# Kernel tuning notes

Measured on AMD Instinct MI355X. Metric: run time of the kernel, lower is better.

## Reference

```python
import math
import jax, jax.numpy as jnp
from jax import lax

D_MODEL = 2048
BATCH = 2
SEQ = 16384
DEPTH = 1
DEC_BATCH = 32
DEC_SEQ = 64
PAST_LEN = 1024

CHUNK = 64
N_META = 16
Q_BLOCK = 128
GLA_HEADS = 4
GLA_DK = D_MODEL // (2 * GLA_HEADS)
GLA_DV = D_MODEL // GLA_HEADS
GATE_RANK = 16
GLA_TAU = 16.0
DIFF_HEADS = 8
DIFF_DQK = D_MODEL // (2 * DIFF_HEADS)
DIFF_DV = 2 * DIFF_DQK
ROPE_DIM = DIFF_DQK // 4
ROPE_THETA = 500000.0
D_FF = 4 * D_MODEL
EPS = 1e-6
SPLIT_SIZES = (GLA_HEADS * GLA_DK, GLA_HEADS * GLA_DK, GLA_HEADS * GLA_DV, GATE_RANK, GLA_HEADS * GLA_DV,
               2 * DIFF_HEADS * DIFF_DQK, 2 * DIFF_HEADS * DIFF_DQK, DIFF_HEADS * DIFF_DV, D_MODEL, D_MODEL)
IN_COLS = sum(SPLIT_SIZES)


def rmsnorm(x, g):
    xf = x.astype(jnp.float32)
    y = xf * lax.rsqrt(jnp.mean(jnp.square(xf), axis=-1, keepdims=True) + EPS)
    return (y * g.astype(jnp.float32)).astype(x.dtype)


def rope(x, pos):
    half = ROPE_DIM // 2
    inv_freq = jnp.power(ROPE_THETA, -jnp.arange(0, ROPE_DIM, 2, dtype=jnp.float32) / ROPE_DIM)
    ang = pos[:, None] * inv_freq[None, :]
    cos = jnp.cos(ang)[:, None, None, :]
    sin = jnp.sin(ang)[:, None, None, :]
    xf = x.astype(jnp.float32)
    x1 = xf[..., :half]
    x2 = xf[..., half:ROPE_DIM]
    out = jnp.concatenate([x1 * cos - x2 * sin, x2 * cos + x1 * sin, xf[..., ROPE_DIM:]], axis=-1)
    return out.astype(x.dtype)


def in_projection(u, lp):
    B, T = u.shape[:2]
    z = u @ lp['w_in']
    parts = []
    off = 0
    for size in SPLIT_SIZES:
        parts.append(z[..., off:off + size])
        off += size
    gq, gk, gv, alow, r, dq, dk, dv, ga, gb = parts
    gq = gq.reshape(B, T, GLA_HEADS, GLA_DK) * (GLA_DK ** -0.5)
    gk = gk.reshape(B, T, GLA_HEADS, GLA_DK)
    gv = gv.reshape(B, T, GLA_HEADS, GLA_DV)
    log_a = jax.nn.log_sigmoid((alow @ lp['w_gla_a2'] + lp['b_gla_a']).astype(jnp.float32)) / GLA_TAU
    log_a = log_a.reshape(B, T, GLA_HEADS, GLA_DK)
    dq = dq.reshape(B, T, DIFF_HEADS, 2, DIFF_DQK)
    dk = dk.reshape(B, T, DIFF_HEADS, 2, DIFF_DQK)
    dv = dv.reshape(B, T, DIFF_HEADS, DIFF_DV)
    return gq, gk, gv, log_a, r, dq, dk, dv, ga, gb


def gla_chunk(S, q, k, v, log_a):
    T = q.shape[1]
    b = jnp.cumsum(log_a, axis=1)
    qf = q.astype(jnp.float32)
    kf = k.astype(jnp.float32)
    vf = v.astype(jnp.float32)
    Sf = S.astype(jnp.float32)
    inter = jnp.einsum('bthc,bhcv->bthv', qf * jnp.exp(b), Sf)
    causal = jnp.tril(jnp.ones((T, T), dtype=bool))[None, :, :, None, None]
    rel = jnp.where(causal, b[:, :, None] - b[:, None], -jnp.inf)
    scores = jnp.einsum('bthc,bshc,btshc->bhts', qf, kf, jnp.exp(rel))
    intra = jnp.einsum('bhts,bshv->bthv', scores, vf)
    b_last = b[:, -1]
    k_dec = kf * jnp.exp(b_last[:, None] - b)
    S_new = jnp.exp(b_last)[..., None] * Sf + jnp.einsum('bshc,bshv->bhcv', k_dec, vf)
    return (inter + intra).astype(v.dtype), S_new.astype(S.dtype)


def diff_lambda(lp, lam_init):
    f = jnp.float32
    return (jnp.exp(jnp.sum(lp['diff_lq1'].astype(f) * lp['diff_lk1'].astype(f)))
            - jnp.exp(jnp.sum(lp['diff_lq2'].astype(f) * lp['diff_lk2'].astype(f))) + lam_init)


def diff_attend(q, k, v, mask, lam):
    s = jnp.einsum('bqhmd,bkhmd->bhmqk', q, k).astype(jnp.float32) * (DIFF_DQK ** -0.5)
    s = jnp.where(mask, s, -jnp.inf)
    p = jax.nn.softmax(s, axis=-1)
    pd = p[:, :, 0] - lam * p[:, :, 1]
    return jnp.einsum('bhqk,bkhv->bqhv', pd.astype(v.dtype), v)


def merge_and_ffn(x, o_gla, r, o_diff, ga, gb, lp, lam_init):
    B, T = x.shape[:2]
    a = rmsnorm(o_gla, lp['gla_norm']).reshape(B, T, GLA_HEADS * GLA_DV) * jax.nn.silu(r)
    d = (rmsnorm(o_diff, lp['diff_norm']) * (1.0 - lam_init)).reshape(B, T, DIFF_HEADS * DIFF_DV)
    mix = jax.nn.sigmoid(ga) * (a @ lp['w_br_gla']) + jax.nn.sigmoid(gb) * (d @ lp['w_br_diff'])
    h = x + rmsnorm(mix @ lp['w_o'], lp['norm_mix_post'])
    m = jnp.square(jax.nn.relu(rmsnorm(h, lp['norm_ffn_pre']) @ lp['w_ff1'])) @ lp['w_ff2']
    return h + rmsnorm(m, lp['norm_ffn_post'])


def prompt_layer(x, lp, lam_init):
    Bp, L = x.shape[:2]
    n_real = L - N_META
    u = rmsnorm(x, lp['norm_mix_pre'])
    gq, gk, gv, log_a, r, dq, dk, dv, ga, gb = in_projection(u, lp)
    S0 = jnp.zeros((Bp, GLA_HEADS, GLA_DK, GLA_DV), dtype=x.dtype)
    o_meta, S = gla_chunk(S0, gq[:, :N_META], gk[:, :N_META], gv[:, :N_META], log_a[:, :N_META])

    def to_chunks(t):
        return jnp.moveaxis(t[:, N_META:].reshape((Bp, n_real // CHUNK, CHUNK) + t.shape[2:]), 1, 0)

    def step(S_c, xs):
        o, S_n = gla_chunk(S_c, *xs)
        return S_n, o

    S_fin, o_real = lax.scan(step, S, (to_chunks(gq), to_chunks(gk), to_chunks(gv), to_chunks(log_a)))
    o_real = jnp.moveaxis(o_real, 0, 1).reshape(Bp, n_real, GLA_HEADS, GLA_DV)
    o_gla = jnp.concatenate([o_meta, o_real], axis=1)
    pos = jnp.arange(L, dtype=jnp.float32)
    dq = rope(dq, pos)
    dk = rope(dk, pos)
    lam = diff_lambda(lp, lam_init)
    o_dmeta = diff_attend(dq[:, :N_META], dk[:, :N_META], dv[:, :N_META],
                          jnp.ones((N_META, N_META), dtype=bool), lam)
    key_chunk = jnp.concatenate([-jnp.ones((N_META,), jnp.int32), jnp.arange(n_real, dtype=jnp.int32) // CHUNK])
    n_blk = n_real // Q_BLOCK
    q_blocks = jnp.moveaxis(dq[:, N_META:].reshape(Bp, n_blk, Q_BLOCK, DIFF_HEADS, 2, DIFF_DQK), 1, 0)

    def attend_block(args):
        qb, i = args
        q_chunk = (i * Q_BLOCK + jnp.arange(Q_BLOCK, dtype=jnp.int32)) // CHUNK
        mask = key_chunk[None, :] <= q_chunk[:, None]
        return diff_attend(qb, dk, dv, mask, lam)

    o_dreal = lax.map(attend_block, (q_blocks, jnp.arange(n_blk, dtype=jnp.int32)))
    o_dreal = jnp.moveaxis(o_dreal, 0, 1).reshape(Bp, n_real, DIFF_HEADS, DIFF_DV)
    o_diff = jnp.concatenate([o_dmeta, o_dreal], axis=1)
    y = merge_and_ffn(x, o_gla, r, o_diff, ga, gb, lp, lam_init)
    return y, dk, dv, S_fin


def sample_layer(x, cache_k_l, cache_v_l, state_l, lp, lam_init):
    T = x.shape[1]
    P = cache_k_l.shape[1]
    u = rmsnorm(x, lp['norm_mix_pre'])
    gq, gk, gv, log_a, r, dq, dk, dv, ga, gb = in_projection(u, lp)
    o_gla, S_new = gla_chunk(state_l, gq, gk, gv, log_a)
    pos = jnp.arange(T, dtype=jnp.float32) + P
    dq = rope(dq, pos)
    dk = rope(dk, pos)
    lam = diff_lambda(lp, lam_init)
    k_all = jnp.concatenate([cache_k_l.astype(dk.dtype), dk], axis=1)
    v_all = jnp.concatenate([cache_v_l.astype(dv.dtype), dv], axis=1)
    o_diff = diff_attend(dq, k_all, v_all, jnp.ones((T, P + T), dtype=bool), lam)
    y = merge_and_ffn(x, o_gla, r, o_diff, ga, gb, lp, lam_init)
    return y, dk, dv, S_new


def setup_inputs(seed: int = 0) -> dict:
    key = jax.random.key(seed)
    ks = jax.random.split(key, 24)
    f32 = jnp.float32

    def nrm(k, shape, scale=1.0):
        return jax.random.normal(k, shape, f32) * scale

    def gain(k, n):
        return 1.0 + 0.02 * jax.random.normal(k, (DEPTH, n), f32)

    return {
        'x_prompt': nrm(ks[0], (BATCH, SEQ, D_MODEL)),
        'x_sample': nrm(ks[1], (DEC_BATCH, DEC_SEQ, D_MODEL)),
        'cache_k': nrm(ks[2], (DEPTH, DEC_BATCH, PAST_LEN, DIFF_HEADS, 2, DIFF_DQK)),
        'cache_v': nrm(ks[3], (DEPTH, DEC_BATCH, PAST_LEN, DIFF_HEADS, DIFF_DV)),
        'state_gla': nrm(ks[4], (DEPTH, DEC_BATCH, GLA_HEADS, GLA_DK, GLA_DV), 0.5),
        'meta': nrm(ks[5], (N_META, D_MODEL)),
        'norm_mix_pre': gain(ks[6], D_MODEL),
        'w_in': nrm(ks[7], (DEPTH, D_MODEL, IN_COLS), D_MODEL ** -0.5),
        'w_gla_a2': nrm(ks[8], (DEPTH, GATE_RANK, GLA_HEADS * GLA_DK), GATE_RANK ** -0.5),
        'b_gla_a': nrm(ks[9], (DEPTH, GLA_HEADS * GLA_DK), 0.1),
        'gla_norm': gain(ks[10], GLA_DV),
        'diff_lq1': nrm(ks[11], (DEPTH, DIFF_DQK), 0.1),
        'diff_lk1': nrm(ks[12], (DEPTH, DIFF_DQK), 0.1),
        'diff_lq2': nrm(ks[13], (DEPTH, DIFF_DQK), 0.1),
        'diff_lk2': nrm(ks[14], (DEPTH, DIFF_DQK), 0.1),
        'diff_norm': gain(ks[15], DIFF_DV),
        'w_br_gla': nrm(ks[16], (DEPTH, GLA_HEADS * GLA_DV, D_MODEL), (GLA_HEADS * GLA_DV) ** -0.5),
        'w_br_diff': nrm(ks[17], (DEPTH, DIFF_HEADS * DIFF_DV, D_MODEL), (DIFF_HEADS * DIFF_DV) ** -0.5),
        'w_o': nrm(ks[18], (DEPTH, D_MODEL, D_MODEL), D_MODEL ** -0.5),
        'norm_mix_post': gain(ks[19], D_MODEL),
        'norm_ffn_pre': gain(ks[20], D_MODEL),
        'w_ff1': nrm(ks[21], (DEPTH, D_MODEL, D_FF), D_MODEL ** -0.5),
        'w_ff2': nrm(ks[22], (DEPTH, D_FF, D_MODEL), D_FF ** -0.5),
        'norm_ffn_post': gain(ks[23], D_MODEL),
    }


def reference(x_prompt, x_sample, cache_k, cache_v, state_gla, meta, norm_mix_pre, w_in, w_gla_a2,
              b_gla_a, gla_norm, diff_lq1, diff_lk1, diff_lq2, diff_lk2, diff_norm, w_br_gla, w_br_diff,
              w_o, norm_mix_post, norm_ffn_pre, w_ff1, w_ff2, norm_ffn_post):
    Bp = x_prompt.shape[0]
    hp = jnp.concatenate([jnp.broadcast_to(meta[None].astype(x_prompt.dtype), (Bp, N_META, D_MODEL)),
                          x_prompt], axis=1)
    hs = x_sample
    kp_list, vp_list, sp_list, ks_list, vs_list, ss_list = [], [], [], [], [], []
    for l in range(DEPTH):
        lp = {
# ... rest of the reference not shown
```

## Files before the change

kernel.hip:

```cpp
#include <hip/hip_runtime.h>
#include <cstdio>
#include <cstdint>

#define GAS __attribute__((address_space(1)))
#define LAS __attribute__((address_space(3)))
typedef unsigned short bf16_t;
typedef short bf16x8 __attribute__((ext_vector_type(8)));
typedef short s16x4 __attribute__((ext_vector_type(4)));
typedef float f32x4 __attribute__((ext_vector_type(4)));
typedef float f32x2 __attribute__((ext_vector_type(2)));
typedef float f32x16 __attribute__((ext_vector_type(16)));
typedef unsigned u32x4 __attribute__((ext_vector_type(4)));
typedef unsigned u32x2 __attribute__((ext_vector_type(2)));
typedef GAS unsigned gu32;

__device__ __forceinline__ unsigned cvt_pk_bf16(float lo, float hi) { unsigned r; asm volatile("v_cvt_pk_bf16_f32 %0, %1, %2" : "=v"(r) : "v"(lo), "v"(hi)); return r; }
__device__ __forceinline__ float bf_lo(unsigned w) { return __uint_as_float(w << 16); }
__device__ __forceinline__ float bf_hi(unsigned w) { return __uint_as_float(w & 0xffff0000u); }
__device__ __forceinline__ float bf2f(bf16_t b) { return __uint_as_float(((unsigned)b) << 16); }
__device__ __forceinline__ unsigned f2bf(float f) { unsigned u = __float_as_uint(f); return (u + 0x7fffu + ((u >> 16) & 1u)) >> 16; }
__device__ __forceinline__ int lane_id() { int l; asm volatile("v_mbcnt_lo_u32_b32 %0, -1, 0\n\tv_mbcnt_hi_u32_b32 %0, -1, %0" : "=v"(l) :: "memory"); return l; }
__device__ __forceinline__ float xor1(float v) { return __int_as_float(__builtin_amdgcn_update_dpp(0, __float_as_int(v), 0xB1, 0xf, 0xf, false)); }
__device__ __forceinline__ float sigmoidf_(float x) { return __builtin_amdgcn_rcpf(1.0f + __expf(-x)); }

constexpr int DM = 2048, NBATCH = 2, SEQ = 16384, NMETA = 16, LP = SEQ + NMETA;
constexpr int BS = 16640, PADR = 240;
constexpr int NSMP = 32, TSMP = 64, PAST = 1024;
constexpr int SR0 = NBATCH * BS;
constexpr int TP = SR0 + NSMP * TSMP;
constexpr int NCHUNK = TP / 64;
constexpr int DFF = 8192;
constexpr float EPS = 1e-6f;
constexpr int N1 = 12544;

constexpr size_t O_YP = 0, O_YS = 67108864, O_KP = 71303168, O_VP = 138477568, O_SP = 205651968, O_KS = 206700544, O_VS = 210894848, O_SS = 215089152, O_END = 231866368;

__host__ __device__ __forceinline__ int v_img_off(int key, int col) { const int sg = (key & 3) + 4 * ((key >> 4) & 1) + 8 * ((key >> 2) & 3);
    return ((col >> 5) * 32 + sg) * 64 + ((((col >> 4) & 1) ^ ((sg >> 2) & 1)) * 32) + (col & 15) * 2; }

namespace pg8 {
constexpr int BM = 256, BK = 64, HALF = 128, HTB = HALF * BK * 2, STAGE_BYTES = 8 * HTB, NXCD = 8;
__host__ __device__ __forceinline__ int lds_byte(int r, int c) { const int st = (r >> 4) * 2 + (c >> 5), rr = r & 15, cc = c & 31, ob = rr * 64 + cc * 2; return st * 1024 + (ob ^ (((ob >> 9) & 1) << 5)); }
__host__ __device__ __forceinline__ void stage_rc(int b, int& R, int& C) { const int st = b / 1024, sb = b % 1024, swz = sb ^ (((sb >> 9) & 1) << 5); R = (st >> 1) * 16 + swz / 64; C = (st & 1) * 32 + (swz % 64) / 2; }
__host__ __device__ __forceinline__ int perm32(int rho) { const int n = rho >> 4, i = rho & 15; return 8 * (i >> 2) + 4 * n + (i & 3); }

struct Unit { int pm, pn, sub; };
__host__ __device__ __forceinline__ size_t b_img_off(int n, int k, int K) { const int r = n & 255, rl = r & 127, g = rl & 31, R = (rl & ~31) + 16 * ((g >> 2) & 1) + 4 * (g >> 3) + (g & 3);
    return (size_t)(n >> 8) * 256 * K * 2 + (size_t)((k >> 6) * 2 + (r >> 7)) * 16384 + lds_byte(R, k & 63); }

__device__ __forceinline__ bool tile_of(long L, int nM, int nN, Unit& u, const int WGM, const bool rev = false) {
    const int nwg = nM * nN; if (L >= nwg) return false;
    int wgid = (int)L; { const int q = nwg / NXCD, r = nwg % NXCD, xcd = wgid % NXCD; int off = wgid / NXCD; if (rev) off = q + (xcd < r ? 1 : 0) - 1 - off;
      wgid = (xcd < r ? xcd * (q + 1) : r * (q + 1) + (xcd - r) * q) + off; }
    const int nig = WGM * nN, gid = wgid / nig, fm = gid * WGM, gsz = (nM - fm) < WGM ? (nM - fm) : WGM;
    u.pm = fm + ((wgid % nig) % gsz); u.pn = (wgid % nig) / gsz; u.sub = 0; return true;
}
struct StaticOrder {
    const bf16_t* A; const bf16_t* Bt; int nM, nN, G, c, K, wgm; bool rev = false;
    __device__ __forceinline__ bool next(int i, Unit& u) const { return tile_of((long)i * G + c, nM, nN, u, wgm, rev); }
    __device__ __forceinline__ void addr(const Unit& u, const char*& a, const char*& b) const { a = (const char*)A + (size_t)u.pm * 256 * K * 2; b = (const char*)Bt + (size_t)u.pn * 256 * K * 2; }
};

template <class Epi, class Sched>
__device__ __forceinline__ void gemm_phase(LAS unsigned char* lds, const int K, const Sched& S, const Epi& E, const int wid) {
    const int lane = lane_id(), tid = wid * 64 + lane, wr = wid >> 2, wc = wid & 3, fr = lane & 15, fq = lane >> 4;
    const int nt = K / BK;
    unsigned voffA[2], voffB[2];
#pragma unroll
    for (int i = 0; i < 2; ++i) { int R, C; stage_rc(tid * 16 + i * 8192, R, C); const int Rb = Epi::PERM ? ((R & ~31) + perm32(R & 31)) : R;
        voffA[i] = (unsigned)(R * K + C) * 2u; voffB[i] = (unsigned)(tid * 16 + i * 8192); (void)Rb; }
    static_assert(Epi::PERM, "the image-major B copies carry the PERM row order");
    const size_t kstepB = 32768, hstepB = 16384;
    const size_t kstep = (size_t)(BK * 2);
    const size_t hstep = (size_t)HALF * K * 2;
    const unsigned ldsw = (unsigned)wid * 1024u;
    const int aoff = lds_byte(wr * 64 + fr, fq * 8), boff = lds_byte(wc * 32 + fr, fq * 8);
#define PG8_SA(b, h) (((b) * 2 + (h)) * HTB)
#define PG8_SB(b, h) ((4 + (b) * 2 + (h)) * HTB)
#define PG8_STAGE(bufoff, gbase, voff) do { _Pragma("unroll") for (int _i = 0; _i < 2; ++_i) \
        __builtin_amdgcn_global_load_lds((const unsigned*)((const char*)(gbase) + (voff)[_i]), (LAS unsigned*)(lds + (bufoff) + ldsw + _i * 8192), 16, 0, 0); } while (0)
#define PG8_LDA(dst, b, h) do { _Pragma("unroll") for (int m = 0; m < 4; ++m) _Pragma("unroll") for (int k = 0; k < 2; ++k) dst[m][k] = *(const LAS bf16x8*)(lds + PG8_SA(b, h) + aoff + m * 2048 + k * 1024); } while (0)
#define PG8_LDB(dst, b, h) do { _Pragma("unroll") for (int n = 0; n < 2; ++n) _Pragma("unroll") for (int k = 0; k < 2; ++k) dst[n][k] = *(const LAS bf16x8*)(lds + PG8_SB(b, h) + boff + n * 2048 + k * 1024); } while (0)
#define PG8_MMA(ai, bj, At, Bt) do { __builtin_amdgcn_s_setprio(1); _Pragma("unroll") for (int m = 0; m < 4; ++m) _Pragma("unroll") for (int n = 0; n < 2; ++n) _Pragma("unroll") for (int k = 0; k < 2; ++k) \
        acc[ai][bj][m][n] = __builtin_amdgcn_mfma_f32_16x16x32_bf16(Bt[n][k], At[m][k], acc[ai][bj][m][n], 0, 0, 0); __builtin_amdgcn_s_setprio(0); } while (0)
#define PG8_WAIT_V(n) asm volatile("s_waitcnt vmcnt(" #n ")" ::: "memory")
#define PG8_WAIT_L(n) asm volatile("s_waitcnt lgkmcnt(" #n ")" ::: "memory")
#define PG8_BAR __builtin_amdgcn_s_barrier()
#define PG8_SCHED __builtin_amdgcn_sched_barrier(0)
    Unit cur, nxt; int ui = 0;
    if (!S.next(0, cur)) return;
    f32x4 acc[2][2][4][2];
#pragma unroll
    for (int a = 0; a < 2; ++a)
#pragma unroll
        for (int b = 0; b < 2; ++b)
#pragma unroll
            for (int m = 0; m < 4; ++m)
#pragma unroll
                for (int n = 0; n < 2; ++n) acc[a][b][m][n] = (f32x4){0.f, 0.f, 0.f, 0.f};
    bf16x8 At[4][2], B0[2][2], B1[2][2];
    const char* cA; const char* cB; S.addr(cur, cA, cB);
    PG8_STAGE(PG8_SB(0, 0), cB, voffB); PG8_STAGE(PG8_SB(0, 1), cB + hstepB, voffB); PG8_STAGE(PG8_SA(0, 0), cA, voffA); PG8_STAGE(PG8_SA(0, 1), cA + hstep, voffA);
    if (wr == 1) PG8_BAR;
    PG8_WAIT_V(2); PG8_BAR;
    PG8_STAGE(PG8_SB(1, 0), cB + kstepB, voffB); PG8_STAGE(PG8_SA(1, 0), cA + kstep, voffA); PG8_STAGE(PG8_SB(1, 1), cB + hstepB + kstepB, voffB);
    PG8_WAIT_V(6); PG8_BAR;
    for (;;) {
// ... 1077 lines not shown
}
__device__ __forceinline__ long row_kv(int row, bool& sample) {
    if (row >= SR0) { sample = true; return row - SR0; }
    sample = false; const int b = row / BS, ri = row - b * BS; return ri >= PADR ? (long)b * LP + (ri - PADR) : -1;
}
__device__ __forceinline__ const float* row_x(const Frame& F, int row, float*& y) {
    if (row >= SR0) { y = outp() + O_YS + (size_t)(row - SR0) * DM; return inp(1) + (size_t)(row - SR0) * DM; }
    const int b = row / BS, ri = row - b * BS;
    if (ri >= 256) { y = outp() + O_YP + ((size_t)b * SEQ + (ri - 256)) * DM; return inp(0) + ((size_t)b * SEQ + (ri - 256)) * DM; }
    y = nullptr; if (ri >= PADR) return inp(5) + (size_t)(ri - PADR) * DM; return nullptr;
}

__device__ __forceinline__ void transpose_item(const float* W, int ldw, int K, int c0, int ncv, int k0, bf16_t* WT, int n0, LAS float* scr, int lane) {
    const int n4 = 4 * (lane & 7);
#pragma unroll
    for (int i = 0; i < 8; ++i) { const int kk = (lane >> 3) + 8 * i;
        const f32x4 v = n4 < ncv ? *(const f32x4*)(W + (size_t)(k0 + kk) * ldw + c0 + n4) : (f32x4){0.f, 0.f, 0.f, 0.f};
        LAS float* d = scr + kk * 33 + n4; d[0] = v[0]; d[1] = v[1]; d[2] = v[2]; d[3] = v[3]; }
    LDS_WAIT(); asm volatile("" ::: "memory");
    const int c = lane & 7;
#pragma unroll
    for (int j = 0; j < 4; ++j) { const int n = (lane >> 3) + 8 * j; const LAS float* s = scr + (8 * c) * 33 + n;
        u32x4 o; o.x = cvt_pk_bf16(s[0 * 33], s[1 * 33]); o.y = cvt_pk_bf16(s[2 * 33], s[3 * 33]); o.z = cvt_pk_bf16(s[4 * 33], s[5 * 33]); o.w = cvt_pk_bf16(s[6 * 33], s[7 * 33]);
        *(GAS u32x4*)((GAS char*)WT + pg8::b_img_off(n0 + n, k0 + 8 * c, K)) = o; }
    LDS_WAIT(); asm volatile("" ::: "memory");
}
__device__ __forceinline__ int w1_src_col(int n) {
    if (n < 4096) return n;
    if (n < 10240) return n + 2064;
    if (n < 12288) return n - 6128;
    if (n < 12304) return n - 8192;
    return -1;
}
__device__ __forceinline__ void rms_row_to_bf16(const float* xrow, const float* g, bf16_t* orow, int lane) {
    GAS unsigned long long* o8 = (GAS unsigned long long*)orow + lane;
    if (!xrow) {
#pragma unroll
        for (int j = 0; j < 8; ++j) o8[64 * j] = 0ull;
        return; }
    const GAS f32x4* xr = (const GAS f32x4*)xrow + lane; const GAS f32x4* gr = (const GAS f32x4*)g + lane;
    f32x4 v[8]; float s = 0.f;
#pragma unroll
    for (int j = 0; j < 8; ++j) { v[j] = xr[64 * j]; s += (v[j].x * v[j].x + v[j].y * v[j].y) + (v[j].z * v[j].z + v[j].w * v[j].w); }
    const float rs = 1.0f / sqrtf(wave_sum(s) * (1.f / DM) + EPS);
#pragma unroll
    for (int j = 0; j < 8; ++j) { const f32x4 gg = gr[64 * j];
        o8[64 * j] = (unsigned long long)cvt_pk_bf16(v[j].x * rs * gg.x, v[j].y * rs * gg.y) | ((unsigned long long)cvt_pk_bf16(v[j].z * rs * gg.z, v[j].w * rs * gg.w) << 32); }
}
constexpr int CV_WG = 32 * 128, CV_SQ = 32 * 64, CV_F1 = 32 * 256, CV_F2 = 128 * 64, CV_TOTAL = CV_WG + 3 * CV_SQ + CV_F1 + CV_F2;
static_assert(CV_TOTAL % 32 == 0, "conv items");
__device__ __forceinline__ void conv_item(Frame& F, int r, LAS float* scr) {
    const float* W; int ldw, K, c0, k0, n0; size_t wt;
    if (r < CV_WG) { const int kb = r / 128, nb = r % 128; W = inp(7); ldw = 16400; K = DM; c0 = 12304 + nb * 32; k0 = kb * 64; wt = WS_WGATE; n0 = nb * 32; }
    else if (r < CV_WG + 3 * CV_SQ) { r -= CV_WG; const int which = r / CV_SQ; r -= which * CV_SQ; const int kb = r / 64, nb = r % 64;
        W = which == 0 ? inp(16) : (which == 1 ? inp(17) : inp(18)); ldw = DM; K = DM; c0 = nb * 32; k0 = kb * 64; wt = which == 0 ? WS_WBRG : (which == 1 ? WS_WBRD : WS_WO); n0 = nb * 32; }
    else if (r < CV_WG + 3 * CV_SQ + CV_F1) { r -= CV_WG + 3 * CV_SQ; const int kb = r / 256, nb = r % 256; W = inp(21); ldw = DFF; K = DM; c0 = nb * 32; k0 = kb * 64; wt = WS_WFF1; n0 = nb * 32; }
    else { r -= CV_WG + 3 * CV_SQ + CV_F1; const int kb = r / 64, nb = r % 64; W = inp(22); ldw = DM; K = DFF; c0 = nb * 32; k0 = kb * 64; wt = WS_WFF2; n0 = nb * 32; }
    transpose_item(W, ldw, K, c0, 32, k0, (bf16_t*)(wsp() + wt), n0, scr, LANE);
}
__device__ __forceinline__ void p0_prologue(Frame& F) {
    LAS float* scr = (LAS float*)(F.lds + RING_OFF + F.wave * 16384);
    const float* w_in = inp(7);
    constexpr int I_W1 = 32 * (N1 / 32);
    for (int it = F.gw; it < I_W1; it += F.NGW) {
        const int kb = it / (N1 / 32), nb = it % (N1 / 32), n0 = nb * 32; const int sc = w1_src_col(n0);
        const int ncv = sc < 0 ? 0 : (n0 == 12288 ? 16 : 32);
        transpose_item(w_in, 16400, DM, sc < 0 ? 0 : sc, ncv, kb * 64, (bf16_t*)(wsp() + WS_W1G), n0, scr, LANE); }
    { float2* tab = (float2*)(wsp() + WS_ROPE);
      for (int i = blockIdx.x * 512 + TID; i < LP * 16; i += F.G * 512) { const int pos = i >> 4, k = i & 15;
          const float invf = powf(500000.0f, -(float)(2 * k) / 32.0f); const float ang = (float)pos * invf; float sn, cs; sincosf(ang, &sn, &cs); tab[i] = make_float2(cs, sn); } }
    { bf16_t* U = (bf16_t*)(outp() + O_YP);
      for (int m = F.gw; m < TP; m += F.NGW) { float* y; const float* x = row_x(F, m, y); rms_row_to_bf16(x, inp(6), U + (size_t)m * DM, LANE); } }
}

struct EpiP1 {
    static constexpr bool PERM = true;
    unsigned char* ws; float* out;
    __device__ __forceinline__ bool operator()(f32x4 (&acc)[2][2][4][2], const pg8::Unit& u, int wr, int wc, int fr, int fq) const {
        const int pn = u.pn; const int row0 = u.pm * 256 + wr * 64 + fr;
        if (pn == 48) {
            if (wc == 0 && fq < 2) { float* A = (float*)(ws + WS_ALOW);
#pragma unroll
                for (int ai = 0; ai < 2; ++ai)
#pragma unroll
                    for (int m = 0; m < 4; ++m) { float* ap = A + (size_t)(row0 + ai * 128 + m * 16) * 16 + 8 * fq; *(f32x4*)ap = acc[ai][0][m][0]; *(f32x4*)(ap + 4) = acc[ai][0][m][1]; } }
            return false; }
        if (pn < 8) {
            const float sc = pn < 4 ? 0.0625f : 1.0f; bf16_t* base = (bf16_t*)(ws + WS_GQK) + (pn < 4 ? (size_t)0 : (size_t)TP * 1024); const int h = pn & 3;
#pragma unroll
            for (int ai = 0; ai < 2; ++ai)
#pragma unroll
                for (int m = 0; m < 4; ++m) { const int row = row0 + ai * 128 + m * 16; bf16_t* rp = base + ((size_t)((row >> 6) * 4 + h) * 64 + (row & 63)) * 256 + wc * 32 + 8 * fq;
#pragma unroll
                    for (int bj = 0; bj < 2; ++bj) { const f32x4 v0 = acc[ai][bj][m][0] * sc, v1 = acc[ai][bj][m][1] * sc;
                        *(u32x4*)(rp + bj * 128) = (u32x4){cvt_pk_bf16(v0[0], v0[1]), cvt_pk_bf16(v0[2], v0[3]), cvt_pk_bf16(v1[0], v1[1]), cvt_pk_bf16(v1[2], v1[3])}; } }
            return false; }
        const bool rope = (pn >= 16 && pn < 32) && wc == 0;
        const bool f32o = (pn >= 24 && pn < 40);
        bf16_t* base; int c0; size_t rpitch = DM, bjs = 128;
        if (pn < 16) { base = (bf16_t*)(ws + WS_GV); c0 = (pn - 8) * 256; }
        else if (pn < 24) { base = (bf16_t*)(ws + WS_DQ); c0 = (pn - 16) * 256; }
        else if (pn < 32) { base = (bf16_t*)(ws + WS_KB) + (size_t)(pn - 24) * 2 * TP * 128; c0 = (pn - 24) * 256; rpitch = 128; bjs = (size_t)TP * 128; }
        else if (pn < 40) { base = (bf16_t*)(ws + WS_VB) + (size_t)(pn - 32) * TP * 256; c0 = (pn - 32) * 256; rpitch = 256; }
        else { base = (bf16_t*)(ws + WS_RB); c0 = (pn - 40) * 256; }
        const bool silu = pn >= 40;
// ... 331 lines not shown
          ss += __shfl_xor(ss, 1); ss += __shfl_xor(ss, 2); ss += __shfl_xor(ss, 4); ss += __shfl_xor(ss, 8); ss += __shfl_xor(ss, 16);
          const float rs = 0.8f / sqrtf(ss * (1.f / 256.f) + EPS);
          u32x4 w;
          w[0] = cvt_pk_bf16(bf_lo(ov[j][0]) * rs * g0[0], bf_hi(ov[j][0]) * rs * g0[1]);
          w[1] = cvt_pk_bf16(bf_lo(ov[j][1]) * rs * g0[2], bf_hi(ov[j][1]) * rs * g0[3]);
          w[2] = cvt_pk_bf16(bf_lo(ov[j][2]) * rs * g1[0], bf_hi(ov[j][2]) * rs * g1[1]);
          w[3] = cvt_pk_bf16(bf_lo(ov[j][3]) * rs * g1[2], bf_hi(ov[j][3]) * rs * g1[3]);
          op[64 * j] = w; } }
}

#define OPAQUE(p) asm volatile("" : "+v"(p))
template <int MODE> struct EpiGate {
    static constexpr bool PERM = true;
    u32x4* st0; const u32x4* st1; bf16_t* O;
    __device__ __forceinline__ bool operator()(f32x4 (&acc)[2][2][4][2], const pg8::Unit& u, int wr, int wc, int fr, int fq) const {
        int tid = (wr * 4 + wc) * 64 + lane_id(); OPAQUE(tid);
        const size_t tb = (size_t)(u.pm * 8 + u.pn) * 8192 + tid;
        u32x4* p0 = st0 + tb; const u32x4* p1 = st1 + tb;
        bf16_t* op = O + (size_t)(u.pm * 256 + wr * 64 + (tid & 15)) * DM + u.pn * 256 + wc * 32 + 8 * ((tid >> 4) & 3);
        constexpr int PD = 4;
        const u32x4* l1 = p1; const u32x4* l0 = p0; u32x4 rb[PD], qb[PD];
        if (MODE != 0) {
#pragma unroll
            for (int k = 0; k < PD; ++k) { rb[k] = *l1; if (MODE == 2) qb[k] = *l0; l1 += 512; l0 += 512; OPAQUE(l1); OPAQUE(l0); }
            __builtin_amdgcn_sched_barrier(0); }
#pragma unroll
        for (int g = 0; g < 16; ++g) { const int ai = g >> 3, bj = (g >> 2) & 1, m = g & 3; const f32x4 x = acc[ai][bj][m][0], y = acc[ai][bj][m][1];
            if (MODE == 0) { *p0 = (u32x4){cvt_pk_bf16(sigmoidf_(x[0]), sigmoidf_(x[1])), cvt_pk_bf16(sigmoidf_(x[2]), sigmoidf_(x[3])), cvt_pk_bf16(sigmoidf_(y[0]), sigmoidf_(y[1])), cvt_pk_bf16(sigmoidf_(y[2]), sigmoidf_(y[3]))}; }
            else { const u32x4 r = rb[g % PD]; const u32x4 q = MODE == 2 ? qb[g % PD] : r;
                if (g + PD < 16) { rb[g % PD] = *l1; if (MODE == 2) qb[g % PD] = *l0; l1 += 512; l0 += 512; OPAQUE(l1); OPAQUE(l0); }
                const f32x4 v0 = x * (f32x4){bf_lo(r[0]), bf_hi(r[0]), bf_lo(r[1]), bf_hi(r[1])}, v1 = y * (f32x4){bf_lo(r[2]), bf_hi(r[2]), bf_lo(r[3]), bf_hi(r[3])};
                if (MODE == 1) { *p0 = (u32x4){cvt_pk_bf16(v0[0], v0[1]), cvt_pk_bf16(v0[2], v0[3]), cvt_pk_bf16(v1[0], v1[1]), cvt_pk_bf16(v1[2], v1[3])}; }
                else { const f32x4 w0 = v0 + (f32x4){bf_lo(q[0]), bf_hi(q[0]), bf_lo(q[1]), bf_hi(q[1])}, w1 = v1 + (f32x4){bf_lo(q[2]), bf_hi(q[2]), bf_lo(q[3]), bf_hi(q[3])};
                    *(u32x4*)(op + (size_t)(ai * 128 + m * 16) * DM + bj * 128) = (u32x4){cvt_pk_bf16(w0[0], w0[1]), cvt_pk_bf16(w0[2], w0[3]), cvt_pk_bf16(w1[0], w1[1]), cvt_pk_bf16(w1[2], w1[3])}; } }
            p0 += 512; OPAQUE(p0); __builtin_amdgcn_sched_barrier(0); }
        return false;
    }
};
template <int ACT> struct EpiBf16 {
    static constexpr bool PERM = true;
    bf16_t* O; int ldc;
    __device__ __forceinline__ bool operator()(f32x4 (&acc)[2][2][4][2], const pg8::Unit& u, int wr, int wc, int fr, int fq) const {
        const int row0 = u.pm * 256 + wr * 64 + fr, col0 = u.pn * 256 + wc * 32 + 8 * fq;
#pragma unroll
        for (int ai = 0; ai < 2; ++ai)
#pragma unroll
            for (int m = 0; m < 4; ++m) { bf16_t* rowp = O + (size_t)(row0 + ai * 128 + m * 16) * ldc + col0;
#pragma unroll
                for (int bj = 0; bj < 2; ++bj) { f32x4 v0 = acc[ai][bj][m][0], v1 = acc[ai][bj][m][1];
                    if (ACT == 1) {
#pragma unroll
                        for (int j = 0; j < 4; ++j) { const float a = fmaxf(v0[j], 0.f), b = fmaxf(v1[j], 0.f); v0[j] = a * a; v1[j] = b * b; } }
                    *(u32x4*)(rowp + bj * 128) = (u32x4){cvt_pk_bf16(v0[0], v0[1]), cvt_pk_bf16(v0[2], v0[3]), cvt_pk_bf16(v1[0], v1[1]), cvt_pk_bf16(v1[2], v1[3])}; } }
        return false;
    }
};

__device__ __forceinline__ void p7_row(Frame& F, int m) {
    const int lane = LANE; float* y; const float* x = row_x(F, m, y);
    bf16_t* u2 = (bf16_t*)(wsp() + WS_GV) + (size_t)m * DM;
    if (!y) { rms_row_to_bf16(nullptr, nullptr, u2, lane); return; }
    const bf16_t* t = (const bf16_t*)(wsp() + WS_GQK) + (size_t)m * DM;
    const GAS f32x4* xr = (const GAS f32x4*)x + lane; const GAS u32x2* tr = (const GAS u32x2*)t + lane;
    f32x4 tv[8]; float s = 0.f;
#pragma unroll
    for (int j = 0; j < 8; ++j) { const u32x2 w = tr[64 * j]; tv[j] = (f32x4){bf_lo(w[0]), bf_hi(w[0]), bf_lo(w[1]), bf_hi(w[1])}; s += (tv[j].x * tv[j].x + tv[j].y * tv[j].y) + (tv[j].z * tv[j].z + tv[j].w * tv[j].w); }
    const float rs = 1.0f / sqrtf(wave_sum(s) * (1.f / DM) + EPS);
    const GAS f32x4* g1 = (const GAS f32x4*)inp(19) + lane; float s2 = 0.f;
#pragma unroll
    for (int j = 0; j < 8; ++j) { const f32x4 hv = xr[64 * j] + tv[j] * rs * g1[64 * j]; tv[j] = hv; s2 += (hv.x * hv.x + hv.y * hv.y) + (hv.z * hv.z + hv.w * hv.w); }
    const float rs2 = 1.0f / sqrtf(wave_sum(s2) * (1.f / DM) + EPS);
    GAS f32x4* yr = (GAS f32x4*)y + lane; const GAS f32x4* g2 = (const GAS f32x4*)inp(20) + lane; GAS unsigned long long* o8 = (GAS unsigned long long*)u2 + lane;
#pragma unroll
    for (int j = 0; j < 8; ++j) { yr[64 * j] = tv[j]; const f32x4 gg = g2[64 * j];
        o8[64 * j] = (unsigned long long)cvt_pk_bf16(tv[j].x * rs2 * gg.x, tv[j].y * rs2 * gg.y) | ((unsigned long long)cvt_pk_bf16(tv[j].z * rs2 * gg.z, tv[j].w * rs2 * gg.w) << 32); }
}
__device__ __forceinline__ void p10_row(Frame& F, int m) {
    const int lane = LANE; float* y; (void)row_x(F, m, y); if (!y) return;
    const bf16_t* t = (const bf16_t*)(wsp() + WS_GQK) + (size_t)m * DM; const GAS u32x2* tr = (const GAS u32x2*)t + lane;
    f32x4 tv[8]; float s = 0.f;
#pragma unroll
    for (int j = 0; j < 8; ++j) { const u32x2 w = tr[64 * j]; tv[j] = (f32x4){bf_lo(w[0]), bf_hi(w[0]), bf_lo(w[1]), bf_hi(w[1])}; s += (tv[j].x * tv[j].x + tv[j].y * tv[j].y) + (tv[j].z * tv[j].z + tv[j].w * tv[j].w); }
    const float rs = 1.0f / sqrtf(wave_sum(s) * (1.f / DM) + EPS);
    GAS f32x4* yr = (GAS f32x4*)y + lane; const GAS f32x4* g = (const GAS f32x4*)inp(23) + lane;
#pragma unroll
    for (int j = 0; j < 8; ++j) yr[64 * j] = yr[64 * j] + tv[j] * rs * g[64 * j];
}
#ifndef PH_MASK
#define PH_MASK 0x7ff
#endif
#ifndef MK_N_LAUNCHES
#define MK_N_LAUNCHES 1
#endif
constexpr int N_PHASES = 11;
constexpr int WGM_P1 = 4, WGM_P5 = 4, WGM_P6 = 4, WGM_P8 = 4, WGM_P9 = 4;
__global__ void __launch_bounds__(512, 2) fwd(Args args) {
    extern __shared__ __attribute__((aligned(16))) unsigned char lds[];
    Frame F;
    F.lds = (LAS unsigned char*)lds; F.MISC = (volatile LAS unsigned*)(F.lds + MISC_OFF);
    F.wave = __builtin_amdgcn_readfirstlane((int)threadIdx.x >> 6);
    F.G = gridDim.x; F.gw = blockIdx.x * 8 + F.wave; F.NGW = F.G * 8;
    for (int u = (int)threadIdx.x; u < (LDS_BYTES - RING_BYTES) / 4; u += 512) ((LAS unsigned*)(F.lds + RING_BYTES))[u] = 0u;
    __syncthreads();
    if (MK_N_LAUNCHES == 1) (void)xcd_barrier_post((unsigned*)(((gu32*)wsp()) + CW_BAR), F.MISC + 8, F.wave);
    const int lo = args.ph_lo, hi = args.ph_hi;
#define IN(k) (lo <= (k) && (k) < hi)
#define SEAM(k) do { if (IN(k) && IN((k) + 1)) { XcdBarrier bar_; bar_.bar = (unsigned*)(((gu32*)wsp()) + CW_BAR); bar_.x = xb_xcc_id(); bar_.st = F.MISC + 8; bar_.wave = F.wave; xcd_barrier(bar_); } } while (0)
    if (((PH_MASK >> 0) & 1) && IN(0)) { p0_prologue(F); } SEAM(0);
    if (((PH_MASK >> 1) & 1) && IN(1)) {
        pg8::StaticOrder S{(const bf16_t*)(outp() + O_YP), (const bf16_t*)(wsp() + WS_W1G), TP / 256, N1 / 256, F.G, (int)blockIdx.x, DM, WGM_P1};
        EpiP1 E{wsp(), outp()};
        pg8::gemm_phase<EpiP1, pg8::StaticOrder>(F.lds + RING_OFF, DM, S, E, F.wave);
    } SEAM(1);
    if (((PH_MASK >> 2) & 1) && IN(2)) {
        for (int un = blockIdx.x; un < NCHUNK * 4; un += F.G) { const int g = un >> 2, h = un & 3;
            if (g < 520 && (g % 260) < 3) continue;
            p2_unit(F, g, h); }
    } SEAM(2);
    if (((PH_MASK >> 3) & 1) && IN(3)) { p3_run(F); } SEAM(3);
    if (((PH_MASK >> 4) & 1) && IN(4)) { for (int m = F.gw; m < TP; m += F.NGW) p4_row(F, m); } SEAM(4);
    if (((PH_MASK >> 5) & 1) && IN(5)) {
        const bf16_t* U = (const bf16_t*)(outp() + O_YP);
        u32x4* sga = (u32x4*)(wsp() + WS_KB); u32x4* sgb = (u32x4*)(wsp() + WS_VB); u32x4* sp = (u32x4*)(wsp() + WS_GQK);
        { pg8::StaticOrder S{U, (const bf16_t*)(wsp() + WS_WGATE), TP / 256, 8, F.G, (int)blockIdx.x, DM, WGM_P5}; EpiGate<0> E{sga, sga, nullptr}; pg8::gemm_phase<EpiGate<0>, pg8::StaticOrder>(F.lds + RING_OFF, DM, S, E, F.wave); }
        { pg8::StaticOrder S{U, (const bf16_t*)(wsp() + WS_WGATE) + (size_t)2048 * DM, TP / 256, 8, F.G, (int)blockIdx.x, DM, WGM_P5}; EpiGate<0> E{sgb, sgb, nullptr}; pg8::gemm_phase<EpiGate<0>, pg8::StaticOrder>(F.lds + RING_OFF, DM, S, E, F.wave); }
        { pg8::StaticOrder S{(const bf16_t*)(wsp() + WS_GV), (const bf16_t*)(wsp() + WS_WBRG), TP / 256, 8, F.G, (int)blockIdx.x, DM, WGM_P5}; EpiGate<1> E{sp, sga, nullptr}; pg8::gemm_phase<EpiGate<1>, pg8::StaticOrder>(F.lds + RING_OFF, DM, S, E, F.wave); }
        { pg8::StaticOrder S{(const bf16_t*)(wsp() + WS_OD), (const bf16_t*)(wsp() + WS_WBRD), TP / 256, 8, F.G, (int)blockIdx.x, DM, WGM_P5}; EpiGate<2> E{sp, sgb, (bf16_t*)(wsp() + WS_DQ)}; pg8::gemm_phase<EpiGate<2>, pg8::StaticOrder>(F.lds + RING_OFF, DM, S, E, F.wave); }
    } SEAM(5);
    if (((PH_MASK >> 6) & 1) && IN(6)) {
        pg8::StaticOrder S{(const bf16_t*)(wsp() + WS_DQ), (const bf16_t*)(wsp() + WS_WO), TP / 256, 8, F.G, (int)blockIdx.x, DM, WGM_P6, true};
        EpiBf16<0> E{(bf16_t*)(wsp() + WS_GQK), DM};
        pg8::gemm_phase<EpiBf16<0>, pg8::StaticOrder>(F.lds + RING_OFF, DM, S, E, F.wave);
    } SEAM(6);
    if (((PH_MASK >> 7) & 1) && IN(7)) {
        for (int m = F.gw; m < TP; m += F.NGW) p7_row(F, m);
    } SEAM(7);
    if (((PH_MASK >> 8) & 1) && IN(8)) {
        pg8::StaticOrder S{(const bf16_t*)(wsp() + WS_GV), (const bf16_t*)(wsp() + WS_WFF1), TP / 256, DFF / 256, F.G, (int)blockIdx.x, DM, WGM_P8};
        EpiBf16<1> E{(bf16_t*)(wsp() + WS_DQ), DFF};
        pg8::gemm_phase<EpiBf16<1>, pg8::StaticOrder>(F.lds + RING_OFF, DM, S, E, F.wave);
    } SEAM(8);
    if (((PH_MASK >> 9) & 1) && IN(9)) {
        pg8::StaticOrder S{(const bf16_t*)(wsp() + WS_DQ), (const bf16_t*)(wsp() + WS_WFF2), TP / 256, 8, F.G, (int)blockIdx.x, DFF, WGM_P9, true};
        EpiBf16<0> E{(bf16_t*)(wsp() + WS_GQK), DM};
        pg8::gemm_phase<EpiBf16<0>, pg8::StaticOrder>(F.lds + RING_OFF, DFF, S, E, F.wave);
    } SEAM(9);
    if (((PH_MASK >> 10) & 1) && IN(10)) { for (int m = F.gw; m < TP; m += F.NGW) p10_row(F, m); }
#undef IN
#undef SEAM
}

extern "C" void kernel_launch(void* const* d_in, const int* in_sizes, int n_in, void* d_out, int out_size, void* d_ws, size_t ws_size, hipStream_t stream) {
    static int grid = 0;
    if (grid == 0) {
        if (n_in != 24 || (size_t)out_size != O_END || ws_size < WS_END) { fprintf(stderr, "kernel_launch: unexpected shapes (n_in %d out %d ws %zu)\n", n_in, out_size, ws_size); grid = -1; return; }
        int dev = 0, cus = 0, per_cu = 0;
        if (hipGetDevice(&dev) != hipSuccess || hipDeviceGetAttribute(&cus, hipDeviceAttributeMultiprocessorCount, dev) != hipSuccess) { grid = -1; return; }
        if (hipFuncSetAttribute((const void*)fwd, hipFuncAttributeMaxDynamicSharedMemorySize, LDS_BYTES) != hipSuccess) { grid = -1; return; }
        if (hipOccupancyMaxActiveBlocksPerMultiprocessor(&per_cu, (const void*)fwd, 512, LDS_BYTES) != hipSuccess || per_cu < 1) { fprintf(stderr, "kernel_launch: occupancy query says %d\n", per_cu); }
        (void)hipGetLastError();
        grid = cus > 256 ? 256 : cus;
    }
    if (grid < 0) return;
    (void)hipMemsetAsync((char*)d_ws + WS_CTL, 0, CTL_ZERO_BYTES, stream);
    Args a{};
    for (int i = 0; i < 24; ++i) a.in[i] = (const float*)d_in[i];
    a.out = (float*)d_out; a.ws = (unsigned char*)d_ws;
    if (MK_N_LAUNCHES == 1) { a.ph_lo = 0; a.ph_hi = N_PHASES; hipLaunchKernelGGL(fwd, dim3(grid), dim3(512), LDS_BYTES, stream, a); }
    else { for (int p = 0; p < N_PHASES; ++p) { a.ph_lo = p; a.ph_hi = p + 1; hipLaunchKernelGGL(fwd, dim3(grid), dim3(512), LDS_BYTES, stream, a); } }
}
```

Before: 9.580 ms.

## Store GEMM A operands in pre-swizzled LDS image layout for contiguous staging

The producers of the GEMM A operands (the prompt RMSNorm, the EpiGate mix output, the FFN pre-norm and the FF1 activation epilogue) now write bf16 rows directly in the tile-major, LDS-swizzled image layout that the B operands already use. The GEMM phases that consume them (P1, the first two P5 gate GEMMs, P6, P8, P9) get contiguous per-thread global_load_lds offsets with fixed k and half strides instead of row-strided addresses. This is meant to make A-tile loads fully contiguous 32 KB blocks with better coalescing. In exchange the producer stores become scattered 8- or 16-byte writes, and it depends on every consumer of these buffers agreeing on the new layout.

```diff
diff --git a/kernel.hip b/kernel.hip
--- a/kernel.hip
+++ b/kernel.hip
@@ -47,6 +47,7 @@
 struct Unit { int pm, pn, sub; };
 __host__ __device__ __forceinline__ size_t b_img_off(int n, int k, int K) { const int r = n & 255, rl = r & 127, g = rl & 31, R = (rl & ~31) + 16 * ((g >> 2) & 1) + 4 * (g >> 3) + (g & 3);
     return (size_t)(n >> 8) * 256 * K * 2 + (size_t)((k >> 6) * 2 + (r >> 7)) * 16384 + lds_byte(R, k & 63); }
+__host__ __device__ __forceinline__ size_t a_img_off(int r, int k, int K) { return (size_t)(r >> 8) * 256 * K * 2 + (size_t)((k >> 6) * 2 + ((r & 255) >> 7)) * 16384 + lds_byte(r & 127, k & 63); }
 
 __device__ __forceinline__ bool tile_of(long L, int nM, int nN, Unit& u, const int WGM, const bool rev = false) {
     const int nwg = nM * nN; if (L >= nwg) return false;
@@ -55,11 +56,13 @@
     const int nig = WGM * nN, gid = wgid / nig, fm = gid * WGM, gsz = (nM - fm) < WGM ? (nM - fm) : WGM;
     u.pm = fm + ((wgid % nig) % gsz); u.pn = (wgid % nig) / gsz; u.sub = 0; return true;
 }
-struct StaticOrder {
+template <bool AI> struct StaticOrderT {
+    static constexpr bool A_IMG = AI;
     const bf16_t* A; const bf16_t* Bt; int nM, nN, G, c, K, wgm; bool rev = false;
     __device__ __forceinline__ bool next(int i, Unit& u) const { return tile_of((long)i * G + c, nM, nN, u, wgm, rev); }
     __device__ __forceinline__ void addr(const Unit& u, const char*& a, const char*& b) const { a = (const char*)A + (size_t)u.pm * 256 * K * 2; b = (const char*)Bt + (size_t)u.pn * 256 * K * 2; }
 };
+using StaticOrder = StaticOrderT<false>; using StaticOrderAI = StaticOrderT<true>;
 
 template <class Epi, class Sched>
 __device__ __forceinline__ void gemm_phase(LAS unsigned char* lds, const int K, const Sched& S, const Epi& E, const int wid) {
@@ -68,11 +71,11 @@
     unsigned voffA[2], voffB[2];
 #pragma unroll
     for (int i = 0; i < 2; ++i) { int R, C; stage_rc(tid * 16 + i * 8192, R, C); const int Rb = Epi::PERM ? ((R & ~31) + perm32(R & 31)) : R;
-        voffA[i] = (unsigned)(R * K + C) * 2u; voffB[i] = (unsigned)(tid * 16 + i * 8192); (void)Rb; }
+        voffA[i] = Sched::A_IMG ? (unsigned)(tid * 16 + i * 8192) : (unsigned)(R * K + C) * 2u; voffB[i] = (unsigned)(tid * 16 + i * 8192); (void)Rb; }
     static_assert(Epi::PERM, "the image-major B copies carry the PERM row order");
     const size_t kstepB = 32768, hstepB = 16384;
-    const size_t kstep = (size_t)(BK * 2);
-    const size_t hstep = (size_t)HALF * K * 2;
+    const size_t kstep = Sched::A_IMG ? (size_t)32768 : (size_t)(BK * 2);
+    const size_t hstep = Sched::A_IMG ? (size_t)16384 : (size_t)HALF * K * 2;
     const unsigned ldsw = (unsigned)wid * 1024u;
     const int aoff = lds_byte(wr * 64 + fr, fq * 8), boff = lds_byte(wc * 32 + fr, fq * 8);
 #define PG8_SA(b, h) (((b) * 2 + (h)) * HTB)
@@ -1216,11 +1219,11 @@
     if (n < 12304) return n - 8192;
     return -1;
 }
-__device__ __forceinline__ void rms_row_to_bf16(const float* xrow, const float* g, bf16_t* orow, int lane) {
-    GAS unsigned long long* o8 = (GAS unsigned long long*)orow + lane;
+__device__ __forceinline__ void rms_row_to_bf16(const float* xrow, const float* g, bf16_t* obase, int m, int lane) {
+#define O8(j) (*(GAS unsigned long long*)((GAS char*)obase + pg8::a_img_off(m, 256 * (j) + 4 * lane, DM)))
     if (!xrow) {
 #pragma unroll
-        for (int j = 0; j < 8; ++j) o8[64 * j] = 0ull;
+        for (int j = 0; j < 8; ++j) O8(j) = 0ull;
         return; }
     const GAS f32x4* xr = (const GAS f32x4*)xrow + lane; const GAS f32x4* gr = (const GAS f32x4*)g + lane;
     f32x4 v[8]; float s = 0.f;
@@ -1229,7 +1232,8 @@
     const float rs = 1.0f / sqrtf(wave_sum(s) * (1.f / DM) + EPS);
 #pragma unroll
     for (int j = 0; j < 8; ++j) { const f32x4 gg = gr[64 * j];
-        o8[64 * j] = (unsigned long long)cvt_pk_bf16(v[j].x * rs * gg.x, v[j].y * rs * gg.y) | ((unsigned long long)cvt_pk_bf16(v[j].z * rs * gg.z, v[j].w * rs * gg.w) << 32); }
+        O8(j) = (unsigned long long)cvt_pk_bf16(v[j].x * rs * gg.x, v[j].y * rs * gg.y) | ((unsigned long long)cvt_pk_bf16(v[j].z * rs * gg.z, v[j].w * rs * gg.w) << 32); }
+#undef O8
 }
 constexpr int CV_WG = 32 * 128, CV_SQ = 32 * 64, CV_F1 = 32 * 256, CV_F2 = 128 * 64, CV_TOTAL = CV_WG + 3 * CV_SQ + CV_F1 + CV_F2;
 static_assert(CV_TOTAL % 32 == 0, "conv items");
@@ -1254,7 +1258,7 @@
       for (int i = blockIdx.x * 512 + TID; i < LP * 16; i += F.G * 512) { const int pos = i >> 4, k = i & 15;
           const float invf = powf(500000.0f, -(float)(2 * k) / 32.0f); const float ang = (float)pos * invf; float sn, cs; sincosf(ang, &sn, &cs); tab[i] = make_float2(cs, sn); } }
     { bf16_t* U = (bf16_t*)(outp() + O_YP);
-      for (int m = F.gw; m < TP; m += F.NGW) { float* y; const float* x = row_x(F, m, y); rms_row_to_bf16(x, inp(6), U + (size_t)m * DM, LANE); } }
+      for (int m = F.gw; m < TP; m += F.NGW) { float* y; const float* x = row_x(F, m, y); rms_row_to_bf16(x, inp(6), U, m, LANE); } }
 }
 
 struct EpiP1 {
@@ -1652,12 +1656,12 @@
                 const f32x4 v0 = x * (f32x4){bf_lo(r[0]), bf_hi(r[0]), bf_lo(r[1]), bf_hi(r[1])}, v1 = y * (f32x4){bf_lo(r[2]), bf_hi(r[2]), bf_lo(r[3]), bf_hi(r[3])};
                 if (MODE == 1) { *p0 = (u32x4){cvt_pk_bf16(v0[0], v0[1]), cvt_pk_bf16(v0[2], v0[3]), cvt_pk_bf16(v1[0], v1[1]), cvt_pk_bf16(v1[2], v1[3])}; }
                 else { const f32x4 w0 = v0 + (f32x4){bf_lo(q[0]), bf_hi(q[0]), bf_lo(q[1]), bf_hi(q[1])}, w1 = v1 + (f32x4){bf_lo(q[2]), bf_hi(q[2]), bf_lo(q[3]), bf_hi(q[3])};
-                    *(u32x4*)(op + (size_t)(ai * 128 + m * 16) * DM + bj * 128) = (u32x4){cvt_pk_bf16(w0[0], w0[1]), cvt_pk_bf16(w0[2], w0[3]), cvt_pk_bf16(w1[0], w1[1]), cvt_pk_bf16(w1[2], w1[3])}; } }
+                    *(u32x4*)((char*)O + pg8::a_img_off(u.pm * 256 + wr * 64 + (tid & 15) + ai * 128 + m * 16, u.pn * 256 + wc * 32 + 8 * ((tid >> 4) & 3) + bj * 128, DM)) = (u32x4){cvt_pk_bf16(w0[0], w0[1]), cvt_pk_bf16(w0[2], w0[3]), cvt_pk_bf16(w1[0], w1[1]), cvt_pk_bf16(w1[2], w1[3])}; } }
             p0 += 512; OPAQUE(p0); __builtin_amdgcn_sched_barrier(0); }
         return false;
     }
 };
-template <int ACT> struct EpiBf16 {
+template <int ACT, bool IMG = false> struct EpiBf16 {
     static constexpr bool PERM = true;
     bf16_t* O; int ldc;
     __device__ __forceinline__ bool operator()(f32x4 (&acc)[2][2][4][2], const pg8::Unit& u, int wr, int wc, int fr, int fq) const {
@@ -1671,15 +1675,15 @@
                     if (ACT == 1) {
 #pragma unroll
                         for (int j = 0; j < 4; ++j) { const float a = fmaxf(v0[j], 0.f), b = fmaxf(v1[j], 0.f); v0[j] = a * a; v1[j] = b * b; } }
-                    *(u32x4*)(rowp + bj * 128) = (u32x4){cvt_pk_bf16(v0[0], v0[1]), cvt_pk_bf16(v0[2], v0[3]), cvt_pk_bf16(v1[0], v1[1]), cvt_pk_bf16(v1[2], v1[3])}; } }
+                    *(u32x4*)(IMG ? (bf16_t*)((char*)O + pg8::a_img_off(row0 + ai * 128 + m * 16, col0 + bj * 128, ldc)) : rowp + bj * 128) = (u32x4){cvt_pk_bf16(v0[0], v0[1]), cvt_pk_bf16(v0[2], v0[3]), cvt_pk_bf16(v1[0], v1[1]), cvt_pk_bf16(v1[2], v1[3])}; } }
         return false;
     }
 };
 
 __device__ __forceinline__ void p7_row(Frame& F, int m) {
     const int lane = LANE; float* y; const float* x = row_x(F, m, y);
-    bf16_t* u2 = (bf16_t*)(wsp() + WS_GV) + (size_t)m * DM;
-    if (!y) { rms_row_to_bf16(nullptr, nullptr, u2, lane); return; }
+    bf16_t* u2b = (bf16_t*)(wsp() + WS_GV);
+    if (!y) { rms_row_to_bf16(nullptr, nullptr, u2b, m, lane); return; }
     const bf16_t* t = (const bf16_t*)(wsp() + WS_GQK) + (size_t)m * DM;
     const GAS f32x4* xr = (const GAS f32x4*)x + lane; const GAS u32x2* tr = (const GAS u32x2*)t + lane;
     f32x4 tv[8]; float s = 0.f;
@@ -1690,10 +1694,10 @@
 #pragma unroll
     for (int j = 0; j < 8; ++j) { const f32x4 hv = xr[64 * j] + tv[j] * rs * g1[64 * j]; tv[j] = hv; s2 += (hv.x * hv.x + hv.y * hv.y) + (hv.z * hv.z + hv.w * hv.w); }
     const float rs2 = 1.0f / sqrtf(wave_sum(s2) * (1.f / DM) + EPS);
-    GAS f32x4* yr = (GAS f32x4*)y + lane; const GAS f32x4* g2 = (const GAS f32x4*)inp(20) + lane; GAS unsigned long long* o8 = (GAS unsigned long long*)u2 + lane;
+    GAS f32x4* yr = (GAS f32x4*)y + lane; const GAS f32x4* g2 = (const GAS f32x4*)inp(20) + lane; GAS char* o8b = (GAS char*)u2b;
 #pragma unroll
     for (int j = 0; j < 8; ++j) { yr[64 * j] = tv[j]; const f32x4 gg = g2[64 * j];
-        o8[64 * j] = (unsigned long long)cvt_pk_bf16(tv[j].x * rs2 * gg.x, tv[j].y * rs2 * gg.y) | ((unsigned long long)cvt_pk_bf16(tv[j].z * rs2 * gg.z, tv[j].w * rs2 * gg.w) << 32); }
+        *(GAS unsigned long long*)(o8b + pg8::a_img_off(m, 256 * j + 4 * lane, DM)) = (unsigned long long)cvt_pk_bf16(tv[j].x * rs2 * gg.x, tv[j].y * rs2 * gg.y) | ((unsigned long long)cvt_pk_bf16(tv[j].z * rs2 * gg.z, tv[j].w * rs2 * gg.w) << 32); }
 }
 __device__ __forceinline__ void p10_row(Frame& F, int m) {
     const int lane = LANE; float* y; (void)row_x(F, m, y); if (!y) return;
@@ -1728,9 +1732,9 @@
 #define SEAM(k) do { if (IN(k) && IN((k) + 1)) { XcdBarrier bar_; bar_.bar = (unsigned*)(((gu32*)wsp()) + CW_BAR); bar_.x = xb_xcc_id(); bar_.st = F.MISC + 8; bar_.wave = F.wave; xcd_barrier(bar_); } } while (0)
     if (((PH_MASK >> 0) & 1) && IN(0)) { p0_prologue(F); } SEAM(0);
     if (((PH_MASK >> 1) & 1) && IN(1)) {
-        pg8::StaticOrder S{(const bf16_t*)(outp() + O_YP), (const bf16_t*)(wsp() + WS_W1G), TP / 256, N1 / 256, F.G, (int)blockIdx.x, DM, WGM_P1};
+        pg8::StaticOrderAI S{(const bf16_t*)(outp() + O_YP), (const bf16_t*)(wsp() + WS_W1G), TP / 256, N1 / 256, F.G, (int)blockIdx.x, DM, WGM_P1};
         EpiP1 E{wsp(), outp()};
-        pg8::gemm_phase<EpiP1, pg8::StaticOrder>(F.lds + RING_OFF, DM, S, E, F.wave);
+        pg8::gemm_phase<EpiP1, pg8::StaticOrderAI>(F.lds + RING_OFF, DM, S, E, F.wave);
     } SEAM(1);
     if (((PH_MASK >> 2) & 1) && IN(2)) {
         for (int un = blockIdx.x; un < NCHUNK * 4; un += F.G) { const int g = un >> 2, h = un & 3;
@@ -1742,28 +1746,28 @@
     if (((PH_MASK >> 5) & 1) && IN(5)) {
         const bf16_t* U = (const bf16_t*)(outp() + O_YP);
         u32x4* sga = (u32x4*)(wsp() + WS_KB); u32x4* sgb = (u32x4*)(wsp() + WS_VB); u32x4* sp = (u32x4*)(wsp() + WS_GQK);
-        { pg8::StaticOrder S{U, (const bf16_t*)(wsp() + WS_WGATE), TP / 256, 8, F.G, (int)blockIdx.x, DM, WGM_P5}; EpiGate<0> E{sga, sga, nullptr}; pg8::gemm_phase<EpiGate<0>, pg8::StaticOrder>(F.lds + RING_OFF, DM, S, E, F.wave); }
-        { pg8::StaticOrder S{U, (const bf16_t*)(wsp() + WS_WGATE) + (size_t)2048 * DM, TP / 256, 8, F.G, (int)blockIdx.x, DM, WGM_P5}; EpiGate<0> E{sgb, sgb, nullptr}; pg8::gemm_phase<EpiGate<0>, pg8::StaticOrder>(F.lds + RING_OFF, DM, S, E, F.wave); }
+        { pg8::StaticOrderAI S{U, (const bf16_t*)(wsp() + WS_WGATE), TP / 256, 8, F.G, (int)blockIdx.x, DM, WGM_P5}; EpiGate<0> E{sga, sga, nullptr}; pg8::gemm_phase<EpiGate<0>, pg8::StaticOrderAI>(F.lds + RING_OFF, DM, S, E, F.wave); }
+        { pg8::StaticOrderAI S{U, (const bf16_t*)(wsp() + WS_WGATE) + (size_t)2048 * DM, TP / 256, 8, F.G, (int)blockIdx.x, DM, WGM_P5}; EpiGate<0> E{sgb, sgb, nullptr}; pg8::gemm_phase<EpiGate<0>, pg8::StaticOrderAI>(F.lds + RING_OFF, DM, S, E, F.wave); }
         { pg8::StaticOrder S{(const bf16_t*)(wsp() + WS_GV), (const bf16_t*)(wsp() + WS_WBRG), TP / 256, 8, F.G, (int)blockIdx.x, DM, WGM_P5}; EpiGate<1> E{sp, sga, nullptr}; pg8::gemm_phase<EpiGate<1>, pg8::StaticOrder>(F.lds + RING_OFF, DM, S, E, F.wave); }
         { pg8::StaticOrder S{(const bf16_t*)(wsp() + WS_OD), (const bf16_t*)(wsp() + WS_WBRD), TP / 256, 8, F.G, (int)blockIdx.x, DM, WGM_P5}; EpiGate<2> E{sp, sgb, (bf16_t*)(wsp() + WS_DQ)}; pg8::gemm_phase<EpiGate<2>, pg8::StaticOrder>(F.lds + RING_OFF, DM, S, E, F.wave); }
     } SEAM(5);
     if (((PH_MASK >> 6) & 1) && IN(6)) {
-        pg8::StaticOrder S{(const bf16_t*)(wsp() + WS_DQ), (const bf16_t*)(wsp() + WS_WO), TP / 256, 8, F.G, (int)blockIdx.x, DM, WGM_P6, true};
+        pg8::StaticOrderAI S{(const bf16_t*)(wsp() + WS_DQ), (const bf16_t*)(wsp() + WS_WO), TP / 256, 8, F.G, (int)blockIdx.x, DM, WGM_P6, true};
         EpiBf16<0> E{(bf16_t*)(wsp() + WS_GQK), DM};
-        pg8::gemm_phase<EpiBf16<0>, pg8::StaticOrder>(F.lds + RING_OFF, DM, S, E, F.wave);
+        pg8::gemm_phase<EpiBf16<0>, pg8::StaticOrderAI>(F.lds + RING_OFF, DM, S, E, F.wave);
     } SEAM(6);
     if (((PH_MASK >> 7) & 1) && IN(7)) {
         for (int m = F.gw; m < TP; m += F.NGW) p7_row(F, m);
     } SEAM(7);
     if (((PH_MASK >> 8) & 1) && IN(8)) {
-        pg8::StaticOrder S{(const bf16_t*)(wsp() + WS_GV), (const bf16_t*)(wsp() + WS_WFF1), TP / 256, DFF / 256, F.G, (int)blockIdx.x, DM, WGM_P8};
-        EpiBf16<1> E{(bf16_t*)(wsp() + WS_DQ), DFF};
-        pg8::gemm_phase<EpiBf16<1>, pg8::StaticOrder>(F.lds + RING_OFF, DM, S, E, F.wave);
+        pg8::StaticOrderAI S{(const bf16_t*)(wsp() + WS_GV), (const bf16_t*)(wsp() + WS_WFF1), TP / 256, DFF / 256, F.G, (int)blockIdx.x, DM, WGM_P8};
+        EpiBf16<1, true> E{(bf16_t*)(wsp() + WS_DQ), DFF};
+        pg8::gemm_phase<EpiBf16<1, true>, pg8::StaticOrderAI>(F.lds + RING_OFF, DM, S, E, F.wave);
     } SEAM(8);
     if (((PH_MASK >> 9) & 1) && IN(9)) {
-        pg8::StaticOrder S{(const bf16_t*)(wsp() + WS_DQ), (const bf16_t*)(wsp() + WS_WFF2), TP / 256, 8, F.G, (int)blockIdx.x, DFF, WGM_P9, true};
+        pg8::StaticOrderAI S{(const bf16_t*)(wsp() + WS_DQ), (const bf16_t*)(wsp() + WS_WFF2), TP / 256, 8, F.G, (int)blockIdx.x, DFF, WGM_P9, true};
         EpiBf16<0> E{(bf16_t*)(wsp() + WS_GQK), DM};
-        pg8::gemm_phase<EpiBf16<0>, pg8::StaticOrder>(F.lds + RING_OFF, DFF, S, E, F.wave);
+        pg8::gemm_phase<EpiBf16<0>, pg8::StaticOrderAI>(F.lds + RING_OFF, DFF, S, E, F.wave);
     } SEAM(9);
     if (((PH_MASK >> 10) & 1) && IN(10)) { for (int m = F.gw; m < TP; m += F.NGW) p10_row(F, m); }
 #undef IN
```

New measurement: 9.534 ms (median of 2 runs). Within noise of the previous version (-0.5%).
